# Performance work log

Measured on AMD Instinct MI355X. Metric: run time of the kernel, lower is better.

Reference implementation:

```python
"""One inference step (DEPTH layers) of a hybrid decoder: parallel RWKV-7 time mixing and LFM2-style gated short convolution branches, merged by per-channel sigmoid gates, then a causal ConvFFN (SwiGLU with a width-3 causal depthwise convolution after the up-projection). Pre-RMSNorm, plain residual adds, one final RMSNorm. 16 learned meta tokens are prepended to prompt sequences and dropped from y_prompt.

Inputs:
  x_prompt (BATCH, SEQ, D_MODEL), x_sample (DEC_BATCH, DEC_SEQ, D_MODEL)
  state_wkv      (DEPTH, DEC_BATCH, N_HEADS, HEAD_SIZE, HEAD_SIZE)  RWKV-7 matrix state [value i, key j]
  state_shift    (DEPTH, DEC_BATCH, RWKV_PROJ)     last projected RWKV row (token shift)
  state_sc_conv  (DEPTH, DEC_BATCH, CONV_W-1, D_CONV)  last 2 rows of C*(W_in x)
  state_ffn_conv (DEPTH, DEC_BATCH, CONV_W-1, 2*D_FF)  last 2 up-projected FFN rows
  then weights.
Output tuple:
  (y_prompt (BATCH, SEQ, D_MODEL), y_sample (DEC_BATCH, DEC_SEQ, D_MODEL),
   wkv_prompt (DEPTH, BATCH, N_HEADS, HEAD_SIZE, HEAD_SIZE), wkv_sample (DEPTH, DEC_BATCH, ...),
   shift_prompt (DEPTH, BATCH, RWKV_PROJ), shift_sample (DEPTH, DEC_BATCH, RWKV_PROJ),
   sc_prompt (DEPTH, BATCH, CONV_W-1, D_CONV), sc_sample (DEPTH, DEC_BATCH, CONV_W-1, D_CONV),
   ffn_prompt (DEPTH, BATCH, CONV_W-1, 2*D_FF), ffn_sample (DEPTH, DEC_BATCH, CONV_W-1, 2*D_FF))
"""
import jax, jax.numpy as jnp
from jax import lax

D_MODEL = 1024
BATCH = 8
SEQ = 2048
DEPTH = 1
DEC_BATCH = 128
DEC_SEQ = 4

N_META = 16
D_RWKV = D_MODEL
HEAD_SIZE = 64
N_HEADS = D_RWKV // HEAD_SIZE
D_DECAY_LORA = 64
D_AAA_LORA = 64
D_GATE_LORA = 160
D_CONV = D_MODEL
CONV_W = 3
D_FF = 2816
RWKV_PROJ = 3 * D_RWKV + D_DECAY_LORA + D_AAA_LORA + D_GATE_LORA
SC_PROJ = 3 * D_CONV
GATE_PROJ = 2 * D_MODEL
P_TOTAL = RWKV_PROJ + SC_PROJ + GATE_PROJ
RMS_EPS = 1e-6
GN_EPS = 64e-5


RWKV_SPLITS = [D_RWKV, 2 * D_RWKV, 3 * D_RWKV, 3 * D_RWKV + D_DECAY_LORA,
               3 * D_RWKV + D_DECAY_LORA + D_AAA_LORA]


def rms_norm(x, g):
    xf = x.astype(jnp.float32)
    y = xf * lax.rsqrt(jnp.mean(xf * xf, axis=-1, keepdims=True) + RMS_EPS)
    return (y * g.astype(jnp.float32)).astype(x.dtype)


def causal_dwconv(u, buf, w):
    T = u.shape[1]
    full = jnp.concatenate([buf.astype(u.dtype), u], axis=1)
    out = full[:, 0:T] * w[0]
    for i in range(1, CONV_W):
        out = out + full[:, i:i + T] * w[i]
    return out, full[:, -(CONV_W - 1):]


def wkv7_scan(S0, r, w, k, v, a, b):
    def step(S, inp):
        r_t, w_t, k_t, v_t, a_t, b_t = inp
        sa = jnp.einsum('bhij,bhj->bhi', S, a_t)
        S = (S * w_t[:, :, None, :] + sa[..., None] * b_t[:, :, None, :]
             + v_t[..., None] * k_t[:, :, None, :])
        y = jnp.einsum('bhij,bhj->bhi', S, r_t)
        return S, y
    seq = tuple(jnp.moveaxis(t, 1, 0) for t in (r, w, k, v, a, b))
    S, ys = lax.scan(step, S0, seq)
    return jnp.moveaxis(ys, 0, 1), S


def hybrid_layer(x, s_wkv, s_shift, s_sc, s_ffn, norm1_g, w_in, b_gate, mu_shift, w0,
                 w_decay_up, a0, w_aaa_up, w_gate_up, k_k, k_a, r_k, lnx_g, lnx_b,
                 w_branch_rwkv, w_branch_sc, conv_sc, w_out, norm2_g, w_up, conv_ffn, w_down):
    Bsz, T, _ = x.shape
    xn = rms_norm(x, norm1_g)
    p = xn @ w_in
    p_rwkv = p[..., :RWKV_PROJ]
    p_sc = p[..., RWKV_PROJ:RWKV_PROJ + SC_PROJ]
    p_gate = p[..., RWKV_PROJ + SC_PROJ:] + b_gate

    prev = jnp.concatenate([s_shift[:, None].astype(p.dtype), p_rwkv[:, :-1]], axis=1)
    xs = p_rwkv + (prev - p_rwkv) * mu_shift
    new_shift = p_rwkv[:, -1]
    r, k, v, xw, xa, xg = jnp.split(xs, RWKV_SPLITS, axis=-1)
    w = -jax.nn.softplus(-(w0 + jnp.tanh(xw) @ w_decay_up)) - 0.5
    a = jax.nn.sigmoid(a0 + xa @ w_aaa_up)
    g = jax.nn.sigmoid(xg) @ w_gate_up
    kk = (k * k_k).reshape(Bsz, T, N_HEADS, HEAD_SIZE).astype(jnp.float32)
    kk = kk / jnp.maximum(jnp.linalg.norm(kk, axis=-1, keepdims=True), 1e-12)
    k = k * (1 + (a - 1) * k_a)
    heads = lambda t: t.reshape(Bsz, T, N_HEADS, HEAD_SIZE).astype(jnp.float32)
    r_h, k_h, v_h, a_h = heads(r), heads(k), heads(v), heads(a)
    decay = jnp.exp(-jnp.exp(heads(w)))
    y, S = wkv7_scan(s_wkv.astype(jnp.float32), r_h, decay, k_h, v_h, -kk, kk * a_h)
    mu = jnp.mean(y, axis=-1, keepdims=True)
    var = jnp.mean(jnp.square(y - mu), axis=-1, keepdims=True)
    yn = ((y - mu) * lax.rsqrt(var + GN_EPS)).reshape(Bsz, T, D_RWKV)
    yn = yn * lnx_g.astype(jnp.float32) + lnx_b.astype(jnp.float32)
    bonus = jnp.sum(r_h * k_h * r_k.astype(jnp.float32), axis=-1, keepdims=True) * v_h
    o_a = ((yn + bonus.reshape(Bsz, T, D_RWKV)).astype(x.dtype) * g) @ w_branch_rwkv

    h, Bg, Cg = jnp.split(p_sc, 3, axis=-1)
    conv_out, new_sc = causal_dwconv(Cg * h, s_sc, conv_sc)
    o_b = (Bg * conv_out) @ w_branch_sc

    ga, gb = jnp.split(jax.nn.sigmoid(p_gate), 2, axis=-1)
    x = x + (ga * o_a + gb * o_b) @ w_out

    xn2 = rms_norm(x, norm2_g)
    up = xn2 @ w_up
    upc, new_ffn = causal_dwconv(up, s_ffn, conv_ffn)
    gate, val = jnp.split(upc, 2, axis=-1)
    x = x + (jax.nn.silu(gate) * val) @ w_down
    return x, S.astype(s_wkv.dtype), new_shift, new_sc, new_ffn


def trunk(x, s_wkv, s_shift, s_sc, s_ffn, layer_params, final_norm_g):
    new_wkv, new_shift, new_sc, new_ffn = [], [], [], []
    for l in range(DEPTH):
        x, a, b, c, d = hybrid_layer(x, s_wkv[l], s_shift[l], s_sc[l], s_ffn[l],
                                     *[prm[l] for prm in layer_params])
        new_wkv.append(a); new_shift.append(b); new_sc.append(c); new_ffn.append(d)
    y = rms_norm(x, final_norm_g)
    return y, jnp.stack(new_wkv), jnp.stack(new_shift), jnp.stack(new_sc), jnp.stack(new_ffn)


def setup_inputs(seed: int = 0) -> dict:
    key = jax.random.key(seed)
    ks = iter(jax.random.split(key, 40))
    nrm = lambda shape, s: jax.random.normal(next(ks), shape, jnp.float32) * s
    L = DEPTH
    return {
        "x_prompt": nrm((BATCH, SEQ, D_MODEL), 1.0),
        "x_sample": nrm((DEC_BATCH, DEC_SEQ, D_MODEL), 1.0),
        "state_wkv": nrm((L, DEC_BATCH, N_HEADS, HEAD_SIZE, HEAD_SIZE), 0.1),
        "state_shift": nrm((L, DEC_BATCH, RWKV_PROJ), 1.0),
        "state_sc_conv": nrm((L, DEC_BATCH, CONV_W - 1, D_CONV), 1.0),
        "state_ffn_conv": nrm((L, DEC_BATCH, CONV_W - 1, 2 * D_FF), 1.0),
        "meta_tokens": nrm((N_META, D_MODEL), 1.0),
        "norm1_g": 1.0 + nrm((L, D_MODEL), 0.02),
        "w_in": nrm((L, D_MODEL, P_TOTAL), D_MODEL ** -0.5),
        "b_gate": nrm((L, GATE_PROJ), 0.02),
        "mu_shift": jax.random.uniform(next(ks), (L, RWKV_PROJ), jnp.float32),
        "w0": nrm((L, D_RWKV), 0.5) - 0.5,
        "w_decay_up": nrm((L, D_DECAY_LORA, D_RWKV), 0.1 * D_DECAY_LORA ** -0.5),
        "a0": nrm((L, D_RWKV), 0.1),
        "w_aaa_up": nrm((L, D_AAA_LORA, D_RWKV), 0.1 * D_AAA_LORA ** -0.5),
        "w_gate_up": nrm((L, D_GATE_LORA, D_RWKV), D_GATE_LORA ** -0.5),
        "k_k": 0.85 + nrm((L, D_RWKV), 0.02),
        "k_a": 1.0 + nrm((L, D_RWKV), 0.02),
        "r_k": nrm((L, N_HEADS, HEAD_SIZE), 0.1),
        "lnx_g": 1.0 + nrm((L, D_RWKV), 0.02),
        "lnx_b": nrm((L, D_RWKV), 0.02),
        "w_branch_rwkv": nrm((L, D_RWKV, D_MODEL), D_RWKV ** -0.5),
        "w_branch_sc": nrm((L, D_CONV, D_MODEL), D_CONV ** -0.5),
        "conv_sc": nrm((L, CONV_W, D_CONV), CONV_W ** -0.5),
        "w_out": nrm((L, D_MODEL, D_MODEL), 0.5 * D_MODEL ** -0.5),
        "norm2_g": 1.0 + nrm((L, D_MODEL), 0.02),
        "w_up": nrm((L, D_MODEL, 2 * D_FF), D_MODEL ** -0.5),
        "conv_ffn": nrm((L, CONV_W, 2 * D_FF), CONV_W ** -0.5),
        "w_down": nrm((L, D_FF, D_MODEL), 0.5 * D_FF ** -0.5),
        "final_norm_g": 1.0 + nrm((D_MODEL,), 0.02),
    }


def reference(x_prompt, x_sample, state_wkv, state_shift, state_sc_conv, state_ffn_conv,
              meta_tokens, norm1_g, w_in, b_gate, mu_shift, w0, w_decay_up, a0, w_aaa_up,
              w_gate_up, k_k, k_a, r_k, lnx_g, lnx_b, w_branch_rwkv, w_branch_sc, conv_sc,
              w_out, norm2_g, w_up, conv_ffn, w_down, final_norm_g):
    layer_params = (norm1_g, w_in, b_gate, mu_shift, w0, w_decay_up, a0, w_aaa_up, w_gate_up,
                    k_k, k_a, r_k, lnx_g, lnx_b, w_branch_rwkv, w_branch_sc, conv_sc, w_out,
                    norm2_g, w_up, conv_ffn, w_down)
    dt = x_prompt.dtype
    Bp = x_prompt.shape[0]
    meta = jnp.broadcast_to(meta_tokens.astype(dt)[None], (Bp, N_META, D_MODEL))
    xp = jnp.concatenate([meta, x_prompt], axis=1)
    z_wkv = jnp.zeros((DEPTH, Bp, N_HEADS, HEAD_SIZE, HEAD_SIZE), dt)
    z_shift = jnp.zeros((DEPTH, Bp, RWKV_PROJ), dt)
    z_sc = jnp.zeros((DEPTH, Bp, CONV_W - 1, D_CONV), dt)
    z_ffn = jnp.zeros((DEPTH, Bp, CONV_W - 1, 2 * D_FF), dt)
    yp, wkv_p, shift_p, sc_p, ffn_p = trunk(xp, z_wkv, z_shift, z_sc, z_ffn, layer_params, final_norm_g)
    y_prompt = yp[:, N_META:]
    y_sample, wkv_s, shift_s, sc_s, ffn_s = trunk(x_sample, state_wkv, state_shift, state_sc_conv,
                                                  state_ffn_conv, layer_params, final_norm_g)
    return (y_prompt, y_sample, wkv_p, wkv_s, shift_p, shift_s, sc_p, sc_s, ffn_p, ffn_s)
```

## Files before the change

### kernel.hip

```cpp
#include <hip/hip_runtime.h>
#include <hip/hip_cooperative_groups.h>
#include <stdint.h>
#include <stdio.h>
namespace cg = cooperative_groups;

#ifndef N_LAUNCH_MODE
#define N_LAUNCH_MODE 1
#endif

typedef _Float16 h16;
typedef _Float16 h16x8 __attribute__((ext_vector_type(8)));
typedef _Float16 h16x4 __attribute__((ext_vector_type(4)));
typedef float f32x16 __attribute__((ext_vector_type(16)));
typedef float f32x4 __attribute__((ext_vector_type(4)));
typedef float f32x2 __attribute__((ext_vector_type(2)));

#define FI __device__ __forceinline__

constexpr int DM = 1024;
constexpr int MTOK = 17024;
constexpr int TPR = 2064;
constexpr int NPTOK = 16512;
constexpr int RWP = 3360;
constexpr int PTOT = 8480;
// ... 427 lines not shown
FI float row8_sum(float v) { v += dpp_mov<0xB1>(v); v += dpp_mov<0x4E>(v); v += dpp_mov<0x141>(v); return v; }
FI float row16_sum(float v) { v = row8_sum(v); v += dpp_mov<0x140>(v); return v; }

constexpr size_t OUT_Y_BYTES = 34865152;
constexpr size_t WS_YS = WS_END + 65536;
constexpr size_t WS_RK = WS_YS + 1048576;
FI h16* yrow(const Params& p, int m) {
  return m < NPTOK ? (h16*)((char*)p.out + OUT_Y_BYTES) + (size_t)m * DM : (h16*)(p.ws + WS_YS) + (size_t)(m - NPTOK) * DM;
}

FI void phaseA(const Params& p, char* lds) {
  const int tid = threadIdx.x, lane = tid & 63, wave = tid >> 6, wr = wave >> 1, wc = wave & 1;
  const h16* LA = (const h16*)(p.ws + WS_E);
  h16* DA = (h16*)p.out;
  h16* AA = (h16*)(p.ws + WS_D);
  for (int it = blockIdx.x; it < 16 * NMT; it += gridDim.x) {
    const int j = it / NMT, mt = it - j * NMT;
    const int mbase = mt * 128, which = j >> 3, n0 = (j & 7) * 128;
    f32x4 acc[4][4];
    zero_acc(acc);
    if (which == 0) mainloop(acc, LA, LAW, mbase, (const h16*)(p.ws + WS_WLD) + (size_t)n0 * 64, 64, 64, lds);
    else mainloop(acc, LA + 64, LAW, mbase, (const h16*)(p.ws + WS_WLA) + (size_t)n0 * 64, 64, 64, lds);
    h16* dst = which == 0 ? DA : AA;
    stage_acc(acc, (float*)lds);
    __syncthreads();
    if (which == 0) {
      const float* T = (const float*)lds;
      const int ci = tid >> 5, cq = (tid & 31) * 4, n = n0 + cq;
      const f32x4 bias = *(const f32x4*)(p.in[I_W0] + n);
      f32x4 run = {1.f, 1.f, 1.f, 1.f};
#pragma unroll 1
      for (int rr = 0; rr < 16; ++rr) {
        const int row = ci * 16 + rr, m = mbase + row;
        if (m >= NPTOK && (m & 3) == 0) run = f32x4{1.f, 1.f, 1.f, 1.f};
        const f32x4 x = *(const f32x4*)(T + row * 128 + cq) + bias;
        run = run * f32x4{__expf(-0.60653066f * sigm(x.x)), __expf(-0.60653066f * sigm(x.y)), __expf(-0.60653066f * sigm(x.z)), __expf(-0.60653066f * sigm(x.w))};
        h16x4 h; h[0] = (h16)run.x; h[1] = (h16)run.y; h[2] = (h16)run.z; h[3] = (h16)run.w;
        *(h16x4*)(dst + (size_t)m * DM + n) = h;
      }
    } else {
      const float* T = (const float*)lds;
      const int c8 = (tid & 15) * 8, r0 = tid >> 4, n = n0 + c8;
      const float* w0p = p.in[I_W0]; const float* a0p = p.in[I_A0];
      const F8 bias = ld32((which == 0 ? w0p : a0p) + n);
#pragma unroll 1
      for (int i = 0; i < 8; ++i) {
        const int row = r0 + 16 * i, m = mbase + row;
        const F8 a = ld32(T + row * 128 + c8);
        const f32x4 xa = a.a + bias.a, xb = a.b + bias.b;
        F8 o;
        o.a = f32x4{sigm(xa.x), sigm(xa.y), sigm(xa.z), sigm(xa.w)}; o.b = f32x4{sigm(xb.x), sigm(xb.y), sigm(xb.z), sigm(xb.w)};
        if (which == 0) {
          o.a = f32x4{__expf(-0.60653066f * o.a.x), __expf(-0.60653066f * o.a.y), __expf(-0.60653066f * o.a.z), __expf(-0.60653066f * o.a.w)};
          o.b = f32x4{__expf(-0.60653066f * o.b.x), __expf(-0.60653066f * o.b.y), __expf(-0.60653066f * o.b.z), __expf(-0.60653066f * o.b.w)};
        }
        st16(dst + (size_t)m * DM + n, o);
      }
    }
    __syncthreads();
  }
}

FI void scan_unit(const Params& p, float* sm, int seq, int head, int half) {
  const int tid = threadIdx.x;
  const int T = seq < 8 ? TPR : 4;
  const int mseq = seq < 8 ? seq * TPR : NPTOK + (seq - 8) * 4;
  const h16* PB = (const h16*)(p.ws + WS_B);
  const h16* DA = (const h16*)p.out;
  const h16* AA = (const h16*)(p.ws + WS_D);
  const int rp = tid >> 4, cb = tid & 15;
  const int chp = head * 64 + cb * 4;
  const int row0 = half * 32 + rp * 2;
  f32x2 S0a, S0b, S1a, S1b;
  if (seq >= 8) {
    const float* sp = p.in[I_SWKV] + ((size_t)(seq - 8) * 16 + head) * 4096 + row0 * 64 + cb * 4;
    const f32x4 u = *(const f32x4*)sp, w = *(const f32x4*)(sp + 64);
    S0a = f32x2{u.x, u.y}; S0b = f32x2{u.z, u.w}; S1a = f32x2{w.x, w.y}; S1b = f32x2{w.z, w.w};
  } else { S0a = f32x2{0.f, 0.f}; S0b = S0a; S1a = S0a; S1b = S0a; }
  const f32x4 kkc = *(const f32x4*)(p.in[I_KK] + chp), kac = *(const f32x4*)(p.in[I_KA] + chp), rkc = *(const f32x4*)(p.in[I_RK] + chp);
  float* RKo = (float*)(p.ws + WS_RK);
  const int nch = (T + 15) >> 4;
  h16x2* YPbase = (h16x2*)(sm + 11264);
  h16x4 Apr, Apk, Apv, Apd, Apa, Ape, Bpr, Bpk, Bpv, Bpd, Bpa, Bpe, Cpr, Cpk, Cpv, Cpd, Cpa, Cpe;
#define SC_LOAD(P, T0) do { int mp = (T0) + rp; if (mp > T - 1) mp = T - 1; const size_t mm = (size_t)(mseq + mp); \
    const h16* pp = PB + mm * 3072 + chp; P##pr = *(const h16x4*)pp; P##pk = *(const h16x4*)(pp + 1024); P##pv = *(const h16x4*)(pp + 2048); \
    P##pd = *(const h16x4*)(DA + mm * DM + chp); P##pa = *(const h16x4*)(AA + mm * DM + chp); \
    P##pe = *(const h16x4*)(DA + (mm - (rp > 0 ? 1 : 0)) * DM + chp); } while (0)
#define SC_PREP(P, BUF, T0) do { float* bb = sm + (BUF) * 5632; \
    const f32x4 r4 = {(float)P##pr[0], (float)P##pr[1], (float)P##pr[2], (float)P##pr[3]}; \
    const f32x4 k4 = {(float)P##pk[0], (float)P##pk[1], (float)P##pk[2], (float)P##pk[3]}; \
    const f32x4 v4 = {(float)P##pv[0], (float)P##pv[1], (float)P##pv[2], (float)P##pv[3]}; \
    const f32x4 lam = {(float)P##pd[0], (float)P##pd[1], (float)P##pd[2], (float)P##pd[3]}; \
    f32x4 lam1 = {(float)P##pe[0], (float)P##pe[1], (float)P##pe[2], (float)P##pe[3]}; \
    if (rp == 0) lam1 = f32x4{1.f, 1.f, 1.f, 1.f}; \
    const f32x4 linv = f32x4{__builtin_amdgcn_rcpf(lam.x), __builtin_amdgcn_rcpf(lam.y), __builtin_amdgcn_rcpf(lam.z), __builtin_amdgcn_rcpf(lam.w)}; \
    const f32x4 a4 = {(float)P##pa[0], (float)P##pa[1], (float)P##pa[2], (float)P##pa[3]}; \
    const f32x4 kkv = k4 * kkc; \
    const float ss = row16_sum(kkv.x * kkv.x + kkv.y * kkv.y + kkv.z * kkv.z + kkv.w * kkv.w); \
    const f32x4 kk = kkv * __builtin_amdgcn_rcpf(fmaxf(__builtin_amdgcn_sqrtf(ss), 1e-12f)); \
    const int o = rp * 64 + cb * 4; \
      \
    const f32x4 kp_ = k4 * (1.f + (a4 - 1.f) * kac); \
    { const f32x4 rk4_ = r4 * kp_ * rkc; const float rks_ = row16_sum((rk4_.x + rk4_.y) + (rk4_.z + rk4_.w)); \
      if (half == 0 && cb == 0 && (T0) + rp < T) RKo[(size_t)(mseq + (T0) + rp) * 16 + head] = rks_; } \
    *(f32x4*)(bb + o) = r4 * lam; *(f32x4*)(bb + 1024 + o) = lam; *(f32x4*)(bb + 2048 + o) = kp_ * linv; \
    if ((cb >> 3) == half) *(f32x4*)(bb + 5120 + rp * 32 + (cb & 7) * 4) = v4;     \
    *(f32x4*)(bb + 3072 + o) = -kk * lam1; *(f32x4*)(bb + 4096 + o) = kk * a4 * linv; } while (0)
#define ST_LOAD(X, TT) do { const float* q_ = bb + (TT) * 64 + cb * 4; \
    X##a = *(const f32x4*)(q_ + 3072); X##b = *(const f32x4*)(q_ + 4096); \
    X##k = *(const f32x4*)(q_ + 2048); X##r = *(const f32x4*)q_; X##v = *(const f32x2*)(bb + 5120 + (TT) * 32 + rp * 2); } while (0)
#define LO(v) f32x2{(v).x, (v).y}
#define HI(v) f32x2{(v).z, (v).w}
#define ST_COMP(X, TT) do { \
    f32x2 s0_ = S0a * LO(X##a), s1_ = S1a * LO(X##a); s0_ = S0b * HI(X##a) + s0_; s1_ = S1b * HI(X##a) + s1_; \
    const f32x2 v0_ = {X##v.x, X##v.x}, v1_ = {X##v.y, X##v.y}; \
    const f32x2 u0a_ = LO(X##k) * v0_ + S0a, u0b_ = HI(X##k) * v0_ + S0b; \
    const f32x2 u1a_ = LO(X##k) * v1_ + S1a, u1b_ = HI(X##k) * v1_ + S1b; \
    const float sa0_ = row16_sum(s0_.x + s0_.y), sa1_ = row16_sum(s1_.x + s1_.y); \
    const f32x2 q0_ = {sa0_, sa0_}, q1_ = {sa1_, sa1_}; \
    S0a = LO(X##b) * q0_ + u0a_; S0b = HI(X##b) * q0_ + u0b_; S1a = LO(X##b) * q1_ + u1a_; S1b = HI(X##b) * q1_ + u1b_; \
    f32x2 y0_ = S0a * LO(X##r), y1_ = S1a * LO(X##r); y0_ = S0b * HI(X##r) + y0_; y1_ = S1b * HI(X##r) + y1_; \
    { h16x2 yp_; yp_[0] = (h16)(y0_.x + y0_.y); yp_[1] = (h16)(y1_.x + y1_.y); YP[(TT) * 256 + tid] = yp_; } } while (0)
#define SC_BODY(c, LSET, PSET) do { \
    const int t0 = (c) * 16; \
    const int nt = (T - t0) < 16 ? (T - t0) : 16;       \
    const float* bb = sm + ((c) & 1) * 5632; \
    h16x2* YP = YPbase + ((c) & 1) * 4096; \
    if ((c) + 3 < nch) SC_LOAD(LSET, t0 + 48); \
    if ((c) > 0) SC_YRED((c) - 1, 16); \
    { \
      f32x4 Aa, Ab, Ak, Ar; f32x2 Av; \
      f32x4 Ba, Bb, Bk, Br; f32x2 Bv; \
      ST_LOAD(A, 0); \
      for (int tt = 0; tt < nt; tt += 2) { \
        ST_LOAD(B, tt + 1); \
        ST_COMP(A, tt); \
        const int tn = tt + 2 < nt ? tt + 2 : tt; \
        ST_LOAD(A, tn); \
        ST_COMP(B, tt + 1); \
      } \
    } \
    {   \
      const f32x4 ll_ = *(const f32x4*)(bb + 1024 + (nt - 1) * 64 + cb * 4); \
      S0a = S0a * LO(ll_); S0b = S0b * HI(ll_); S1a = S1a * LO(ll_); S1b = S1b * HI(ll_); } \
    if ((c) + 1 < nch) SC_PREP(PSET, ((c) + 1) & 1, t0 + 16);     \
    __syncthreads(); } while (0)
#define SC_YRED(CC, NT) do { if (rp < (NT)) { \
      const uint4* q_ = (const uint4*)(YPbase + ((CC) & 1) * 4096 + rp * 256 + cb * 16); \
      float a0_ = 0.f, a1_ = 0.f; \
      _Pragma("unroll") for (int e_ = 0; e_ < 4; ++e_) { \
        const uint4 w_ = q_[e_]; \
        const h16x2 p0_ = __builtin_bit_cast(h16x2, w_.x), p1_ = __builtin_bit_cast(h16x2, w_.y), p2_ = __builtin_bit_cast(h16x2, w_.z), p3_ = __builtin_bit_cast(h16x2, w_.w); \
        a0_ += ((float)p0_[0] + (float)p1_[0]) + ((float)p2_[0] + (float)p3_[0]); \
        a1_ += ((float)p0_[1] + (float)p1_[1]) + ((float)p2_[1] + (float)p3_[1]); \
      } \
      h16x2 yh; yh[0] = (h16)a0_; yh[1] = (h16)a1_; \
      *(h16x2*)(yrow(p, mseq + (CC) * 16 + rp) + head * 64 + half * 32 + cb * 2) = yh; } } while (0)
  SC_LOAD(A, 0);
  if (nch > 1) { SC_LOAD(B, 16); SC_LOAD(C, 32); }
  SC_PREP(A, 0, 0);
  __syncthreads();
  for (int c = 0; c < nch; c += 3) {
    SC_BODY(c, A, B);
    if (c + 1 < nch) SC_BODY(c + 1, B, C);
    if (c + 2 < nch) SC_BODY(c + 2, C, A);
  }
#undef SC_BODY
  SC_YRED(nch - 1, T - (nch - 1) * 16);
#undef SC_YRED
  {
    float* op = p.out + O_WKV + ((size_t)seq * 16 + head) * 4096 + row0 * 64 + cb * 4;
    *(f32x4*)op = f32x4{S0a.x, S0a.y, S0b.x, S0b.y}; *(f32x4*)(op + 64) = f32x4{S1a.x, S1a.y, S1b.x, S1b.y};
  }
  __syncthreads();
#undef SC_LOAD
#undef SC_PREP
#undef ST_LOAD
#undef ST_COMP
#undef LO
#undef HI
}

FI void phase3(const Params& p, char* lds) {
  float* sm = (float*)lds;
  const int G = gridDim.x, b = blockIdx.x;
  for (int u = b; u < 256; u += G) scan_unit(p, sm, u >> 5, (u >> 1) & 15, u & 1);
  if (G > 256) {
    if (b >= 256) {
      for (int u = b - 256; u < 4096; u += G - 256) scan_unit(p, sm, 8 + (u >> 5), (u >> 1) & 15, u & 1);
      for (int it = 2144 + (b - 256); it < 5024; it += G - 256) transpose_item(p, sm, it);
    }
  }
  else {
    for (int u = b; u < 4096; u += G) scan_unit(p, sm, 8 + (u >> 5), (u >> 1) & 15, u & 1);
    for (int it = 2144 + b; it < 5024; it += G) transpose_item(p, sm, it);
  }
}

FI void phase3b(const Params& p, char* lds) {
  const int tid = threadIdx.x;
  const h16* LA = (const h16*)(p.ws + WS_E);
  const h16* PB = (const h16*)(p.ws + WS_B);
  h16* AZ = (h16*)(p.ws + WS_D);
  const float* RK = (const float*)(p.ws + WS_RK);
  h16* TG = (h16*)lds;
  const int c8 = (tid & 15) * 8, r0 = tid >> 4;
  for (int it = blockIdx.x; it < 8 * NMT; it += gridDim.x) {
    const int j = it / NMT, mt = it - j * NMT;
    const int mbase = mt * 128, n0 = j * 128;
    {
      f32x4 acc[4][4];
      zero_acc(acc);
      mainloop(acc, LA + 128, LAW, mbase, (const h16*)(p.ws + WS_WLG) + (size_t)n0 * 192, 192, 192, lds);
      stage16(acc, TG);
    }
    __syncthreads();
    const int ch = n0 + c8;
    const F8 lg = ld32(p.in[I_LNG] + ch), lb = ld32(p.in[I_LNB] + ch);
#pragma unroll 1
    for (int i = 0; i < 8; ++i) {
      const int row = r0 + 16 * i, m = mbase + row;
      const F8 y = ld16(yrow(p, m) + ch);
      const F8 v = ld16(PB + (size_t)m * 3072 + 2048 + ch);
      const F8 g = ld16(TG + row * 128 + c8);
      const float rk = RK[(size_t)m * 16 + (ch >> 6)];
      const f32x4 ys = y.a + y.b;
      const float mean = row8_sum((ys.x + ys.y) + (ys.z + ys.w)) * (1.f / 64.f);
      F8 d; d.a = y.a - mean; d.b = y.b - mean;
      const f32x4 d2 = d.a * d.a + d.b * d.b;
      const float var = row8_sum((d2.x + d2.y) + (d2.z + d2.w)) * (1.f / 64.f);
      const float rs = rsqrtf(var + 64e-5f);
      F8 z;
      z.a = (d.a * rs * lg.a + lb.a + v.a * rk) * g.a;
      z.b = (d.b * rs * lg.b + lb.b + v.b * rk) * g.b;
      st16(AZ + (size_t)m * DM + ch, z);
    }
    __syncthreads();
  }
}

FI void phase4(const Params& p, char* lds) {
  const int tid = threadIdx.x;
  const h16* XN = (const h16*)(p.ws + WS_A);
  const h16* ZA = (const h16*)(p.ws + WS_D);
  const h16* ZB = (const h16*)(p.ws + WS_C);
  const h16* WinT = (const h16*)(p.ws + WS_WIN);
  const h16* WA = (const h16*)(p.ws + WS_WA);
  const h16* WB = (const h16*)(p.ws + WS_WB);
  h16* MG = (h16*)(p.ws + WS_B);
  h16* G2 = (h16*)(p.ws + WS_B + OUT_Y_BYTES);
  h16* T0 = (h16*)lds; h16* T1 = T0 + 16384;
  const int c8 = (tid & 15) * 8, r0 = tid >> 4;
  for (int it = blockIdx.x; it < 8 * NMT; it += gridDim.x) {
    const int j = it / NMT, mt = it - j * NMT;
    const int mbase = mt * 128, n0 = j * 128, n = n0 + c8;
    {
      f32x4 acc[4][4], acc2[4][4];
      zero_acc(acc); zero_acc(acc2);
      mainloop2(acc, acc2, XN, DM, mbase, WinT + (size_t)(6528 + n0) * DM, WinT + (size_t)(7552 + n0) * DM, DM, DM, lds);
      stage16(acc, T0); stage16(acc2, T1);
    }
    __syncthreads();
    {
      const F8 ba = ld32(p.in[I_BG] + n), bb = ld32(p.in[I_BG] + 1024 + n);
#pragma unroll 1
      for (int i = 0; i < 8; ++i) {
        const int row = r0 + 16 * i; const size_t o = (size_t)(mbase + row) * DM + n;
        const F8 a = ld16(T0 + row * 128 + c8), b = ld16(T1 + row * 128 + c8);
        const f32x4 xa = a.a + ba.a, xb = a.b + ba.b, ya = b.a + bb.a, yb = b.b + bb.b;
        F8 ga, gb;
        ga.a = f32x4{sigm(xa.x), sigm(xa.y), sigm(xa.z), sigm(xa.w)}; ga.b = f32x4{sigm(xb.x), sigm(xb.y), sigm(xb.z), sigm(xb.w)};
        gb.a = f32x4{sigm(ya.x), sigm(ya.y), sigm(ya.z), sigm(ya.w)}; gb.b = f32x4{sigm(yb.x), sigm(yb.y), sigm(yb.z), sigm(yb.w)};
        st16(MG + o, ga); st16(G2 + o, gb);
      }
    }
    __syncthreads();
  }
  for (int it = blockIdx.x; it < 8 * NMT; it += gridDim.x) {
    const int j = it / NMT, mt = it - j * NMT;
    const int mbase = mt * 128, n0 = j * 128, n = n0 + c8;
    {
      uint32_t pk[4][4][2];
#pragma unroll 1
      for (int pass = 0; pass < 2; ++pass) {
        f32x4 acc[4][4];
        zero_acc(acc);
        mainloop(acc, pass == 0 ? ZA : ZB, DM, mbase, (pass == 0 ? WA : WB) + (size_t)n0 * DM, DM, DM, lds);
        if (pass == 0) pack_acc(acc, pk);
        else { stage16_pk(pk, T0); stage16(acc, T1); }
      }
    }
    __syncthreads();
#pragma unroll 1
    for (int i = 0; i < 8; ++i) {
      const int row = r0 + 16 * i; const size_t o = (size_t)(mbase + row) * DM + n;
      const h16x8 oa = *(const h16x8*)(T0 + row * 128 + c8), ob = *(const h16x8*)(T1 + row * 128 + c8);
      const h16x8 ga = *(const h16x8*)(MG + o), gb = *(const h16x8*)(G2 + o);
      *(h16x8*)(MG + o) = ga * oa + gb * ob;
    }
    __syncthreads();
  }
}

FI void phase5(const Params& p, char* lds) {
  const int tid = threadIdx.x, lane = tid & 63, wave = tid >> 6, wr = wave >> 1, wc = wave & 1;
  const h16* MG = (const h16*)(p.ws + WS_B);
  const h16* WO = (const h16*)(p.ws + WS_WO);
  h16* X1 = (h16*)(p.ws + WS_A);
  for (int it = blockIdx.x; it < 8 * NMT; it += gridDim.x) {
    const int j = it / NMT, mt = it - j * NMT;
    const int mbase = mt * 128, n0 = j * 128;
    f32x4 acc[4][4];
    zero_acc(acc);
    mainloop(acc, MG, DM, mbase, WO + (size_t)n0 * DM, DM, DM, lds);
    stage_acc(acc, (float*)lds);
    __syncthreads();
    {
      const float* T = (const float*)lds;
      const int c8 = (tid & 15) * 8, r0 = tid >> 4, n = n0 + c8;
#pragma unroll 1
      for (int i = 0; i < 8; ++i) {
        const int row = r0 + 16 * i, m = mbase + row;
        const F8 a = ld32(T + row * 128 + c8), x = ld32(xrow(p, m) + n);
        F8 o; o.a = x.a + a.a; o.b = x.b + a.b;
        st16(X1 + (size_t)m * DM + n, o);
      }
    }
    __syncthreads();
  }
}

FI void phase7(const Params& p, char* lds) {
  const int tid = threadIdx.x;
  const h16* XN2 = (const h16*)(p.ws + WS_D);
  const h16* WUP = (const h16*)(p.ws + WS_WUP);
  h16* HH = (h16*)(p.ws + WS_B);
  h16* TG = (h16*)lds; h16* TV = TG + 16384;
  const int c8 = (tid & 15) * 8, r0 = tid >> 4;
  for (int it = blockIdx.x; it < 22 * NMT_H; it += gridDim.x) {
    const int j = it / NMT_H, mt = it - j * NMT_H;
    const int mbase = mt * 126 - 2, n0 = j * 128;
    {
      f32x4 acc[4][4], acc2[4][4];
      zero_acc(acc); zero_acc(acc2);
      mainloop2(acc, acc2, XN2, DM, mbase, WUP + (size_t)n0 * DM, WUP + (size_t)(DFF + n0) * DM, DM, DM, lds);
      stage16(acc, TG); stage16(acc2, TV);
    }
    __syncthreads();
    const int cgc = n0 + c8, cvc = DFF + n0 + c8;
    const float* cw = p.in[I_CFFN];
    const h16x8 g0 = cvth(ld32(cw + cgc)), g1 = cvth(ld32(cw + 5632 + cgc)), g2 = cvth(ld32(cw + 11264 + cgc));
    const h16x8 v0 = cvth(ld32(cw + cvc)), v1 = cvth(ld32(cw + 5632 + cvc)), v2 = cvth(ld32(cw + 11264 + cvc));
#pragma unroll 1
    for (int i = 0; i < 8; ++i) {
      const int row = r0 + 16 * i, m = mbase + row;
      if (row < 2 || m >= MTOK) continue;
      const Tok k = tokinfo(m);
      const h16x8 gc = *(const h16x8*)(TG + row * 128 + c8), vc = *(const h16x8*)(TV + row * 128 + c8);
      h16x8 gp1, gp2, vp1, vp2;
      const float* st = p.in[I_SFFN] + (size_t)(k.seq - 8) * 11264;
      conv_prev16(TG, row, c8, k, st + cgc, 5632, gp1, gp2);
      conv_prev16(TV, row, c8, k, st + cvc, 5632, vp1, vp2);
      const h16x8 cgh = g0 * gp2 + g1 * gp1 + g2 * gc;
      const h16x8 cvh = v0 * vp2 + v1 * vp1 + v2 * vc;
      const F8 cg_ = cvtf(cgh);
      F8 sl;
      sl.a = f32x4{cg_.a.x * sigm(cg_.a.x), cg_.a.y * sigm(cg_.a.y), cg_.a.z * sigm(cg_.a.z), cg_.a.w * sigm(cg_.a.w)};
      sl.b = f32x4{cg_.b.x * sigm(cg_.b.x), cg_.b.y * sigm(cg_.b.y), cg_.b.z * sigm(cg_.b.z), cg_.b.w * sigm(cg_.b.w)};
      *(h16x8*)(HH + (size_t)m * DFF + n0 + c8) = cvth(sl) * cvh;
      if (k.t >= k.T - 2) {
        float* fo = p.out + O_FFN + (size_t)k.seq * 11264 + (k.t - (k.T - 2)) * 5632;
        st32(fo + cgc, cvtf(gc)); st32(fo + cvc, cvtf(vc));
      }
    }
    __syncthreads();
  }
}

FI void phase8_epi(h16* X1, const h16* T, int mbase, int n0) {
  const int tid = threadIdx.x, c8 = (tid & 15) * 8, r0 = tid >> 4, n = n0 + c8;
#pragma unroll 1
  for (int i = 0; i < 8; ++i) {
    const int row = r0 + 16 * i, m = mbase + row;
    h16* q = X1 + (size_t)m * DM + n;
    const F8 a = ld16(T + row * 128 + c8), x = ld16(q);
    F8 o; o.a = x.a + a.a; o.b = x.b + a.b;
    st16(q, o);
  }
}
FI void phase8(const Params& p, char* lds) {
  const h16* HH = (const h16*)(p.ws + WS_B);
  const h16* WDN = (const h16*)(p.ws + WS_WDN);
  h16* X1 = (h16*)(p.ws + WS_A);
  h16* T0 = (h16*)lds; h16* T1 = T0 + 16384;
  const int G = gridDim.x, NP = 4 * NMT;
  const int nfull = (NP / G) * G;
  for (int it = blockIdx.x; it < nfull; it += G) {
    const int jp = it / NMT, mt = it - jp * NMT;
    const int mbase = mt * 128, n0 = jp * 256;
    {
      f32x4 acc[4][4], acc2[4][4];
      zero_acc(acc); zero_acc(acc2);
      mainloop2(acc, acc2, HH, DFF, mbase, WDN + (size_t)n0 * DFF, WDN + (size_t)(n0 + 128) * DFF, DFF, DFF, lds);
      stage16(acc, T0); stage16(acc2, T1);
    }
    __syncthreads();
    phase8_epi(X1, T0, mbase, n0);
    phase8_epi(X1, T1, mbase, n0 + 128);
    __syncthreads();
  }
  const int nrest = (NP - nfull) * 2;
  for (int w = blockIdx.x; w < nrest; w += G) {
    const int it = nfull + (w >> 1);
    const int jp = it / NMT, mt = it - jp * NMT;
    const int mbase = mt * 128, n0 = jp * 256 + (w & 1) * 128;
    {
      f32x4 acc[4][4];
      zero_acc(acc);
      mainloop(acc, HH, DFF, mbase, WDN + (size_t)n0 * DFF, DFF, DFF, lds);
      stage16(acc, T0);
    }
    __syncthreads();
    phase8_epi(X1, T0, mbase, n0);
    __syncthreads();
  }
}

constexpr int NPHASE = 11;

#define XB_TMO      128
#define XB_XCNT(j)  (256  + 64 * (j))
#define XB_XSUB(j)  (1280 + 64 * (j))
#define XB_XGEN(j)  (2304 + 64 * (j))
#define XB_TOP      3328
#define XB_TOPGEN   3392
#define XCD_BAR_WORDS 3456
#define XB_SPIN_CAP (1u << 18)
FI unsigned xb_ld(unsigned* p)              { return __hip_atomic_load(p, __ATOMIC_RELAXED, __HIP_MEMORY_SCOPE_AGENT); }
FI unsigned xb_add(unsigned* p, unsigned v) { return __hip_atomic_fetch_add(p, v, __ATOMIC_RELAXED, __HIP_MEMORY_SCOPE_AGENT); }
FI unsigned xb_xcc_id() { return (unsigned)__builtin_amdgcn_s_getreg((3 << 11) | 20) & 0xFu; }
#define XB_SPIN(cond, bar) do { unsigned _sp = 0; while (cond) { __builtin_amdgcn_s_sleep(1); \
    if ((++_sp & 255u) == 0u) { if (xb_ld(&(bar)[XB_TMO])) break; if (_sp > XB_SPIN_CAP) { atomicAdd(&(bar)[XB_TMO], 1u); break; } } } } while (0)
struct XcdBarrier { unsigned* bar; unsigned x; volatile unsigned* st; };
FI XcdBarrier xcd_barrier_post(unsigned* bar, volatile unsigned* st) {
  XcdBarrier b; b.bar = bar; b.x = xb_xcc_id(); b.st = st;
  if (threadIdx.x == 0) (void)xb_add(&bar[XB_XCNT(b.x)], 1u);
  return b;
}
FI void xcd_barrier_complete(unsigned* bar, unsigned x, unsigned& nloc, unsigned& nx) {
  const unsigned G = gridDim.x * gridDim.y * gridDim.z;
  unsigned sum, cnt, mine, sp = 0u;
  for (;;) {
    sum = 0u; cnt = 0u; mine = 0u;
#pragma unroll
    for (unsigned j = 0; j < 16; ++j) { const unsigned c = xb_ld(&bar[XB_XCNT(j)]); sum += c; cnt += (c > 0u) ? 1u : 0u; mine = (j == x) ? c : mine; }
    if (sum == G) break;
    __builtin_amdgcn_s_sleep(1);
    if ((++sp & 255u) == 0u) { if (xb_ld(&bar[XB_TMO])) break; if (sp > XB_SPIN_CAP) { atomicAdd(&bar[XB_TMO], 1u); break; } }
  }
  nloc = mine > 0u ? mine : 1u; nx = cnt > 0u ? cnt : 1u;
}
FI void xcd_barrier(const XcdBarrier& b) {
  asm volatile("s_waitcnt vmcnt(0)" ::: "memory");
  __syncthreads();
  if (threadIdx.x == 0) {
    unsigned* bar = b.bar;
    __builtin_amdgcn_s_waitcnt(0);
    unsigned nloc = b.st[0], nx = b.st[1];
    if (nloc == 0u) { xcd_barrier_complete(bar, b.x, nloc, nx); b.st[0] = nloc; b.st[1] = nx; }
    const unsigned old = xb_add(&bar[XB_XSUB(b.x)], 1u);
    const unsigned gen = old / nloc;
    if (old + 1u == (gen + 1u) * nloc) {
      __builtin_amdgcn_fence(__ATOMIC_RELEASE, "agent");
      asm volatile("s_waitcnt vmcnt(0)" ::: "memory");
      const unsigned og = xb_add(&bar[XB_TOP], 1u);
      const unsigned tg = og / nx;
      if (og + 1u == (tg + 1u) * nx) xb_add(&bar[XB_TOPGEN], 1u);
      else XB_SPIN(xb_ld(&bar[XB_TOPGEN]) == tg, bar);
      __builtin_amdgcn_fence(__ATOMIC_ACQUIRE, "agent");
      xb_add(&bar[XB_XGEN(b.x)], 1u);
      asm volatile("s_waitcnt vmcnt(0)" ::: "memory");
    } else {
      XB_SPIN(xb_ld(&bar[XB_XGEN(b.x)]) == gen, bar);
      __builtin_amdgcn_fence(__ATOMIC_ACQUIRE, "agent");
      asm volatile("s_waitcnt vmcnt(0)" ::: "memory");
    }
  }
  __syncthreads();
}

template <int PH> FI void run_phase(const Params& p, char* lds) {
  if (PH == 0) phase0(p, lds);
  if (PH == 1) phase1(p, lds);
  if (PH == 2) phaseA(p, lds);
  if (PH == 3) phase3(p, lds);
  if (PH == 4) phase3b(p, lds);
  if (PH == 5) phase4(p, lds);
  if (PH == 6) phase5(p, lds);
  if (PH == 7) rms_rows(p, 1, (const float*)(p.ws + WS_A), p.in[I_N2G], (h16*)(p.ws + WS_D), blockIdx.x * 4 + (threadIdx.x >> 6), gridDim.x * 4);
  if (PH == 8) phase7(p, lds);
  if (PH == 9) phase8(p, lds);
  if (PH == 10) rms_rows(p, 2, (const float*)(p.ws + WS_A), p.in[I_FNG], nullptr, blockIdx.x * 4 + (threadIdx.x >> 6), gridDim.x * 4);
}

template <int PH> __global__ void __launch_bounds__(256, 1) mega_one(Params p) {
  __shared__ __attribute__((aligned(16))) char lds[77824 + 16];
  run_phase<PH>(p, lds);
}

#if N_LAUNCH_MODE == 1
__global__ void __launch_bounds__(256, 2) mega(Params p) {
  __shared__ __attribute__((aligned(16))) char lds[77824 + 16];
  volatile unsigned* st = (volatile unsigned*)(lds + 77824);
  if (threadIdx.x < 4) st[threadIdx.x] = 0u;
  __syncthreads();
  if (p.ph_lo < 0) cg::this_grid().sync();
  XcdBarrier xb = xcd_barrier_post((unsigned*)(p.ws + WS_END), st);
  run_phase<0>(p, lds); xcd_barrier(xb);
  run_phase<1>(p, lds); xcd_barrier(xb);
  run_phase<2>(p, lds); xcd_barrier(xb);
  run_phase<3>(p, lds); xcd_barrier(xb);
  run_phase<4>(p, lds); xcd_barrier(xb);
  run_phase<5>(p, lds); xcd_barrier(xb);
  run_phase<6>(p, lds); xcd_barrier(xb);
  run_phase<7>(p, lds); xcd_barrier(xb);
  run_phase<8>(p, lds); xcd_barrier(xb);
  run_phase<9>(p, lds); xcd_barrier(xb);
  run_phase<10>(p, lds);
}
#endif

extern "C" void kernel_launch(void* const* d_in, const int* in_sizes, int n_in, void* d_out, int out_size,
                              void* d_ws, size_t ws_size, hipStream_t stream) {
  static int grid = 0;
  if (!grid) {
    int dev = 0, cus = 0, per_cu = 0;
    (void)hipGetDevice(&dev);
    (void)hipDeviceGetAttribute(&cus, hipDeviceAttributeMultiprocessorCount, dev);
#if N_LAUNCH_MODE == 1
    (void)hipOccupancyMaxActiveBlocksPerMultiprocessor(&per_cu, mega, 256, 0);
#else
    per_cu = 2;
#endif
    if (per_cu < 1) per_cu = 1;
    if (per_cu > 2) per_cu = 2;
    grid = cus * per_cu;
    if (ws_size < WS_RK + 1179648) fprintf(stderr, "workspace too small: %zu < %zu\n", ws_size, (size_t)WS_END);
  }
  Params p{};
  for (int i = 0; i < 30; ++i) p.in[i] = (const float*)d_in[i];
  p.out = (float*)d_out;
  p.ws = (char*)d_ws;
#if N_LAUNCH_MODE == 1
  p.ph_lo = 0; p.ph_hi = NPHASE;
  (void)hipMemsetAsync((char*)d_ws + WS_END, 0, XCD_BAR_WORDS * 4, stream);
  void* args[] = {&p};
  hipError_t e = hipLaunchCooperativeKernel((void*)mega, dim3(grid), dim3(256), args, 0, stream);
  if (e != hipSuccess) fprintf(stderr, "cooperative launch failed: %s (grid %d)\n", hipGetErrorString(e), grid);
#else
  p.ph_lo = 0; p.ph_hi = NPHASE;
  hipLaunchKernelGGL(mega_one<0>, dim3(grid), dim3(256), 0, stream, p);
  hipLaunchKernelGGL(mega_one<1>, dim3(grid), dim3(256), 0, stream, p);
  hipLaunchKernelGGL(mega_one<2>, dim3(grid), dim3(256), 0, stream, p);
  hipLaunchKernelGGL(mega_one<3>, dim3(grid), dim3(256), 0, stream, p);
  hipLaunchKernelGGL(mega_one<4>, dim3(grid), dim3(256), 0, stream, p);
  hipLaunchKernelGGL(mega_one<5>, dim3(grid), dim3(256), 0, stream, p);
  hipLaunchKernelGGL(mega_one<6>, dim3(grid), dim3(256), 0, stream, p);
  hipLaunchKernelGGL(mega_one<7>, dim3(grid), dim3(256), 0, stream, p);
  hipLaunchKernelGGL(mega_one<8>, dim3(grid), dim3(256), 0, stream, p);
  hipLaunchKernelGGL(mega_one<9>, dim3(grid), dim3(256), 0, stream, p);
  hipLaunchKernelGGL(mega_one<10>, dim3(grid), dim3(256), 0, stream, p);
#endif
}
```

Measured before the change: 1.494 ms.

## Widen phase5 output-projection tiles to 128x256 with split tail scheduling

The output projection in phase5 now computes two adjacent 128-column tiles per work item with the dual-accumulator mainloop, so each A tile is reused across 256 output columns. Leftover work items that do not fill a whole wave of blocks are split back into single 128-wide tiles for better load balance. The accumulators are staged as fp16 instead of fp32 before the residual-add epilogue. This cuts A-operand traffic and LDS footprint, at the cost of more accumulator registers and an extra rounding of the projection output to fp16 before the add.

```diff
diff --git a/kernel.hip b/kernel.hip
--- a/kernel.hip
+++ b/kernel.hip
@@ -753,30 +753,50 @@
   }
 }
 
+FI void phase5_epi(const Params& p, h16* X1, const h16* T, int mbase, int n0) {
+  const int tid = threadIdx.x, c8 = (tid & 15) * 8, r0 = tid >> 4, n = n0 + c8;
+#pragma unroll 1
+  for (int i = 0; i < 8; ++i) {
+    const int row = r0 + 16 * i, m = mbase + row;
+    const F8 a = ld16(T + row * 128 + c8), x = ld32(xrow(p, m) + n);
+    F8 o; o.a = x.a + a.a; o.b = x.b + a.b;
+    st16(X1 + (size_t)m * DM + n, o);
+  }
+}
 FI void phase5(const Params& p, char* lds) {
-  const int tid = threadIdx.x, lane = tid & 63, wave = tid >> 6, wr = wave >> 1, wc = wave & 1;
   const h16* MG = (const h16*)(p.ws + WS_B);
   const h16* WO = (const h16*)(p.ws + WS_WO);
   h16* X1 = (h16*)(p.ws + WS_A);
-  for (int it = blockIdx.x; it < 8 * NMT; it += gridDim.x) {
-    const int j = it / NMT, mt = it - j * NMT;
-    const int mbase = mt * 128, n0 = j * 128;
-    f32x4 acc[4][4];
-    zero_acc(acc);
-    mainloop(acc, MG, DM, mbase, WO + (size_t)n0 * DM, DM, DM, lds);
-    stage_acc(acc, (float*)lds);
-    __syncthreads();
+  h16* T0 = (h16*)lds; h16* T1 = T0 + 16384;
+  const int G = gridDim.x, NP = 4 * NMT;
+  const int nfull = (NP / G) * G;
+  for (int it = blockIdx.x; it < nfull; it += G) {
+    const int jp = it / NMT, mt = it - jp * NMT;
+    const int mbase = mt * 128, n0 = jp * 256;
     {
-      const float* T = (const float*)lds;
-      const int c8 = (tid & 15) * 8, r0 = tid >> 4, n = n0 + c8;
-#pragma unroll 1
-      for (int i = 0; i < 8; ++i) {
-        const int row = r0 + 16 * i, m = mbase + row;
-        const F8 a = ld32(T + row * 128 + c8), x = ld32(xrow(p, m) + n);
-        F8 o; o.a = x.a + a.a; o.b = x.b + a.b;
-        st16(X1 + (size_t)m * DM + n, o);
-      }
-    }
+      f32x4 acc[4][4], acc2[4][4];
+      zero_acc(acc); zero_acc(acc2);
+      mainloop2(acc, acc2, MG, DM, mbase, WO + (size_t)n0 * DM, WO + (size_t)(n0 + 128) * DM, DM, DM, lds);
+      stage16(acc, T0); stage16(acc2, T1);
+    }
+    __syncthreads();
+    phase5_epi(p, X1, T0, mbase, n0);
+    phase5_epi(p, X1, T1, mbase, n0 + 128);
+    __syncthreads();
+  }
+  const int nrest = (NP - nfull) * 2;
+  for (int w = blockIdx.x; w < nrest; w += G) {
+    const int it = nfull + (w >> 1);
+    const int jp = it / NMT, mt = it - jp * NMT;
+    const int mbase = mt * 128, n0 = jp * 256 + (w & 1) * 128;
+    {
+      f32x4 acc[4][4];
+      zero_acc(acc);
+      mainloop(acc, MG, DM, mbase, WO + (size_t)n0 * DM, DM, DM, lds);
+      stage16(acc, T0);
+    }
+    __syncthreads();
+    phase5_epi(p, X1, T0, mbase, n0);
     __syncthreads();
   }
 }
```

After: 1.490 ms. About the same (-0.3%).
